# Performance work log

Measured on AMD Instinct MI355X. Metric: run time of the kernel, lower is better.

Reference implementation:

```python
import math
import jax, jax.numpy as jnp
from jax import lax
import numpy as np


D_MODEL = 1024
BATCH = 1
SEQ = 16384
DEPTH = 1
DEC_BATCH = 16
DEC_SEQ = 32
PAST_LEN = 4096

CHUNK = 64
Q_BLOCK = 128
N_MEM = 256
EPS = 1e-6
NEG_INF = -1e30
MLA_HEADS = 8
MLA_Q_RANK = 384
MLA_KV_RANK = 256
MLA_NOPE = 64
MLA_ROPE = 32
MLA_V = 64
MLA_THETA = 10000.0
MLA_SCALE = (MLA_NOPE + MLA_ROPE) ** -0.5
DIFF_HEADS = 8
DIFF_DC = 32
DIFF_V = 2 * DIFF_DC
DIFF_ROT = DIFF_DC // 4
ROPE_THETA = 500000.0
DIFF_SCALE = DIFF_DC ** -0.5
MEM_HEADS = 4
MEM_DH = 128
MEM_SCALE = MEM_DH ** -0.5
D_FF = 4 * D_MODEL
N_BRANCH = 3
DIFF_QK_W = DIFF_HEADS * 2 * DIFF_DC
DIFF_V_W = DIFF_HEADS * DIFF_V
MEM_W = MEM_HEADS * MEM_DH
MLA_O_W = MLA_HEADS * MLA_V
IN_SIZES = (MLA_Q_RANK, MLA_KV_RANK, MLA_ROPE, DIFF_QK_W, DIFF_QK_W, DIFF_V_W, MEM_W)
IN_SPLIT_POINTS = tuple(int(v) for v in np.cumsum(IN_SIZES)[:-1])
IN_WIDTH = int(sum(IN_SIZES))


def rmsnorm(x, g):
    xf = x.astype(jnp.float32)
    y = xf * lax.rsqrt(jnp.mean(xf * xf, axis=-1, keepdims=True) + EPS)
    return (y * g.astype(jnp.float32)).astype(x.dtype)


def rope(x, pos, rot_dim, theta):
    half = rot_dim // 2
    inv = jnp.power(jnp.float32(theta), -jnp.arange(half, dtype=jnp.float32) * (2.0 / rot_dim))
    ang = pos.astype(jnp.float32)[:, None] * inv[None, :]
    shape = (1, pos.shape[0]) + (1,) * (x.ndim - 3) + (half,)
    c = jnp.cos(ang).reshape(shape)
    s = jnp.sin(ang).reshape(shape)
    xf = x.astype(jnp.float32)
    x1 = xf[..., :half]
    x2 = xf[..., half:rot_dim]
    out = jnp.concatenate([x1 * c - x2 * s, x2 * c + x1 * s, xf[..., rot_dim:]], axis=-1)
    return out.astype(x.dtype)


def sweep_queries(fn, q_args, q_pos):
    t = q_pos.shape[0]
    if t <= Q_BLOCK or t % Q_BLOCK != 0:
        return fn(q_args, q_pos)
    nb = t // Q_BLOCK

    def to_blocks(a):
        return jnp.moveaxis(a.reshape((a.shape[0], nb, Q_BLOCK) + a.shape[2:]), 1, 0)

    def from_blocks(o):
        return jnp.moveaxis(o, 0, 1).reshape((o.shape[1], t) + o.shape[3:])

    blocks = jax.tree_util.tree_map(to_blocks, q_args)
    outs = lax.map(lambda bp: fn(bp[0], bp[1]), (blocks, q_pos.reshape(nb, Q_BLOCK)))
    return jax.tree_util.tree_map(from_blocks, outs)


def memory_kv(mem, norm_g, w_k, w_v):
    b, m, _ = mem.shape
    mn = rmsnorm(mem, norm_g)
    k = jnp.einsum('bmd,de->bme', mn, w_k).reshape(b, m, MEM_HEADS, MEM_DH)
    v = jnp.einsum('bmd,de->bme', mn, w_v).reshape(b, m, MEM_HEADS, MEM_DH)
    return k, v


def layer_forward(x, pos, past, mem_k, mem_v, p, lam_init):
    b, t, _ = x.shape
    f32 = jnp.float32
    xn = rmsnorm(x, p['pre_mix_g'])
    proj = jnp.einsum('btd,de->bte', xn, p['w_in'])
    cq, ckv, kr, dq, dk, dv, mq = jnp.split(proj, IN_SPLIT_POINTS, axis=-1)

    q = jnp.einsum('btr,re->bte', rmsnorm(cq, p['mla_q_norm_g']), p['mla_w_uq'])
    q = q.reshape(b, t, MLA_HEADS, MLA_NOPE + MLA_ROPE)
    q_nope = q[..., :MLA_NOPE]
    q_rope = rope(q[..., MLA_NOPE:], pos, MLA_ROPE, MLA_THETA)
    ckv_new = rmsnorm(ckv, p['mla_kv_norm_g'])
    kr_new = rope(kr[:, :, None, :], pos, MLA_ROPE, MLA_THETA)[:, :, 0, :]

    dq = rope(dq.reshape(b, t, DIFF_HEADS, 2, DIFF_DC), pos, DIFF_ROT, ROPE_THETA)
    dk_new = rope(dk.reshape(b, t, DIFF_HEADS, 2, DIFF_DC), pos, DIFF_ROT, ROPE_THETA)
    dk_new = dk_new.reshape(b, t, DIFF_HEADS, DIFF_V)
    dv_new = dv.reshape(b, t, DIFF_HEADS, DIFF_V)

    mq = mq.reshape(b, t, MEM_HEADS, MEM_DH)

    if past is None:
        ckv_all, kr_all, dk_all, dv_all = ckv_new, kr_new, dk_new, dv_new
    else:
        ckv_all = jnp.concatenate([past[0], ckv_new], axis=1)
        kr_all = jnp.concatenate([past[1], kr_new], axis=1)
        dk_all = jnp.concatenate([past[2], dk_new], axis=1)
        dv_all = jnp.concatenate([past[3], dv_new], axis=1)
    s_len = ckv_all.shape[1]
    k_chunk = jnp.arange(s_len, dtype=jnp.int32) // CHUNK
    k_nope = jnp.einsum('bsr,rhn->bshn', ckv_all, p['mla_w_uk'])
    v_mla = jnp.einsum('bsr,rhv->bshv', ckv_all, p['mla_w_uv'])
    dk_all = dk_all.reshape(b, s_len, DIFF_HEADS, 2, DIFF_DC)
    lam = (jnp.exp(jnp.sum(p['diff_lq1'].astype(f32) * p['diff_lk1'].astype(f32)))
           - jnp.exp(jnp.sum(p['diff_lq2'].astype(f32) * p['diff_lk2'].astype(f32)))
           + lam_init)

    def block(qa, q_pos):
        qn, qr, qd, qm = qa
        mask = k_chunk[None, :] <= (q_pos // CHUNK)[:, None]
        s = (jnp.einsum('bthn,bshn->bhts', qn, k_nope)
             + jnp.einsum('bthe,bse->bhts', qr, kr_all)).astype(f32) * MLA_SCALE
        pm = jax.nn.softmax(jnp.where(mask, s, NEG_INF), axis=-1).astype(v_mla.dtype)
        o_a = jnp.einsum('bhts,bshv->bthv', pm, v_mla)
        sd = jnp.einsum('bthcd,bshcd->bchts', qd, dk_all).astype(f32) * DIFF_SCALE
        pd = jax.nn.softmax(jnp.where(mask, sd, NEG_INF), axis=-1)
        a = (pd[:, 0] - lam * pd[:, 1]).astype(dv_all.dtype)
        o_b = jnp.einsum('bhts,bshv->bthv', a, dv_all)
        sm = jnp.einsum('bthd,bmhd->bhtm', qm, mem_k).astype(f32) * MEM_SCALE
        pmem = jax.nn.softmax(sm, axis=-1).astype(mem_v.dtype)
        o_c = jnp.einsum('bhtm,bmhd->bthd', pmem, mem_v)
        return (o_a, o_b, o_c)

    o_a, o_b, o_c = sweep_queries(block, (q_nope, q_rope, dq, mq), pos)
    o_mla = o_a.reshape(b, t, MLA_O_W)
    o_diff = (rmsnorm(o_b, p['diff_subln_g']) * (1.0 - lam_init)).reshape(b, t, DIFF_V_W)
    o_mem = o_c.reshape(b, t, MEM_W)

    gates = jax.nn.sigmoid(jnp.einsum('btd,de->bte', xn, p['w_gate']) + p['b_gate'])
    gates = gates.reshape(b, t, N_BRANCH, D_MODEL)
    merged = (gates[:, :, 0] * jnp.einsum('bte,ed->btd', o_mla, p['w_o_mla'])
              + gates[:, :, 1] * jnp.einsum('bte,ed->btd', o_diff, p['w_o_diff'])
              + gates[:, :, 2] * jnp.einsum('bte,ed->btd', o_mem, p['w_o_mem']))
    mix = jnp.einsum('btd,de->bte', merged, p['w_out'])
    x = x + rmsnorm(mix, p['post_mix_g'])

    h = rmsnorm(x, p['pre_mlp_g'])
    u = jax.nn.relu(jnp.einsum('btd,df->btf', h, p['w_mlp_up']))
    f = jnp.einsum('btf,fd->btd', u * u, p['w_mlp_down'])
    x = x + rmsnorm(f, p['post_mlp_g'])
    return x, (ckv_new, kr_new, dk_new, dv_new)


def setup_inputs(seed: int = 0) -> dict:
    key = jax.random.key(seed)
    keys = list(jax.random.split(key, 40))

    def nrm(shape, scale=1.0):
        return scale * jax.random.normal(keys.pop(), shape, dtype=jnp.float32)

    def gain(n):
        return 1.0 + 0.05 * nrm((DEPTH, n))

    d = D_MODEL
    return {
        'x_prompt': nrm((BATCH, SEQ, d)),
        'x_sample': nrm((DEC_BATCH, DEC_SEQ, d)),
        'cache_mla_ckv': nrm((DEPTH, DEC_BATCH, PAST_LEN, MLA_KV_RANK)),
        'cache_mla_krope': nrm((DEPTH, DEC_BATCH, PAST_LEN, MLA_ROPE)),
        'cache_diff_k': nrm((DEPTH, DEC_BATCH, PAST_LEN, DIFF_HEADS, DIFF_V)),
        'cache_diff_v': nrm((DEPTH, DEC_BATCH, PAST_LEN, DIFF_HEADS, DIFF_V)),
        'cache_mem_k': nrm((DEPTH, DEC_BATCH, N_MEM, MEM_HEADS, MEM_DH)),
        'cache_mem_v': nrm((DEPTH, DEC_BATCH, N_MEM, MEM_HEADS, MEM_DH)),
        'mem_prompt': nrm((BATCH, N_MEM, d)),
        'pre_mix_g': gain(d),
        'w_in': nrm((DEPTH, d, IN_WIDTH), d ** -0.5),
        'mla_q_norm_g': gain(MLA_Q_RANK),
        'mla_w_uq': nrm((DEPTH, MLA_Q_RANK, MLA_HEADS * (MLA_NOPE + MLA_ROPE)), MLA_Q_RANK ** -0.5),
        'mla_kv_norm_g': gain(MLA_KV_RANK),
        'mla_w_uk': nrm((DEPTH, MLA_KV_RANK, MLA_HEADS, MLA_NOPE), MLA_KV_RANK ** -0.5),
        'mla_w_uv': nrm((DEPTH, MLA_KV_RANK, MLA_HEADS, MLA_V), MLA_KV_RANK ** -0.5),
        'diff_lq1': nrm((DEPTH, DIFF_DC), 0.1),
        'diff_lk1': nrm((DEPTH, DIFF_DC), 0.1),
        'diff_lq2': nrm((DEPTH, DIFF_DC), 0.1),
        'diff_lk2': nrm((DEPTH, DIFF_DC), 0.1),
        'diff_subln_g': gain(DIFF_V),
        'mem_norm_g': gain(d),
        'w_mem_k': nrm((DEPTH, d, MEM_W), d ** -0.5),
        'w_mem_v': nrm((DEPTH, d, MEM_W), d ** -0.5),
        'w_o_mla': nrm((DEPTH, MLA_O_W, d), MLA_O_W ** -0.5),
        'w_o_diff': nrm((DEPTH, DIFF_V_W, d), DIFF_V_W ** -0.5),
        'w_o_mem': nrm((DEPTH, MEM_W, d), MEM_W ** -0.5),
        'w_gate': nrm((DEPTH, d, N_BRANCH * d), d ** -0.5),
        'b_gate': nrm((DEPTH, N_BRANCH * d), 0.01),
        'w_out': nrm((DEPTH, d, d), d ** -0.5),
        'post_mix_g': gain(d),
        'pre_mlp_g': gain(d),
        'w_mlp_up': nrm((DEPTH, d, D_FF), d ** -0.5),
        'w_mlp_down': nrm((DEPTH, D_FF, d), D_FF ** -0.5),
        'post_mlp_g': gain(d),
    }


def reference(x_prompt, x_sample, cache_mla_ckv, cache_mla_krope, cache_diff_k, cache_diff_v,
              cache_mem_k, cache_mem_v, mem_prompt, pre_mix_g, w_in, mla_q_norm_g, mla_w_uq,
              mla_kv_norm_g, mla_w_uk, mla_w_uv, diff_lq1, diff_lk1, diff_lq2, diff_lk2,
              diff_subln_g, mem_norm_g, w_mem_k, w_mem_v, w_o_mla, w_o_diff, w_o_mem, w_gate,
              b_gate, w_out, post_mix_g, pre_mlp_g, w_mlp_up, w_mlp_down, post_mlp_g):
    past_len = cache_mla_ckv.shape[2]
    pos_p = jnp.arange(x_prompt.shape[1], dtype=jnp.int32)
    pos_s = past_len + jnp.arange(x_sample.shape[1], dtype=jnp.int32)
    xp, xs = x_prompt, x_sample
    p_ckv, p_kr, p_dk, p_dv, p_mk, p_mv = [], [], [], [], [], []
    s_ckv, s_kr, s_dk, s_dv = [], [], [], []
    for l in range(DEPTH):
        lam_init = 0.8 - 0.6 * math.exp(-0.3 * l)
        p = {
            'pre_mix_g': pre_mix_g[l], 'w_in': w_in[l],
            'mla_q_norm_g': mla_q_norm_g[l], 'mla_w_uq': mla_w_uq[l],
            'mla_kv_norm_g': mla_kv_norm_g[l], 'mla_w_uk': mla_w_uk[l], 'mla_w_uv': mla_w_uv[l],
            'diff_lq1': diff_lq1[l], 'diff_lk1': diff_lk1[l],
            'diff_lq2': diff_lq2[l], 'diff_lk2': diff_lk2[l], 'diff_subln_g': diff_subln_g[l],
            'w_o_mla': w_o_mla[l], 'w_o_diff': w_o_diff[l], 'w_o_mem': w_o_mem[l],
            'w_gate': w_gate[l], 'b_gate': b_gate[l], 'w_out': w_out[l],
            'post_mix_g': post_mix_g[l], 'pre_mlp_g': pre_mlp_g[l],
# ... rest of the reference not shown
```

## Files before the change

kernel.hip:

```cpp
#include <hip/hip_runtime.h>
#include <hip/hip_cooperative_groups.h>
#include <cstdio>
#include <cstdint>
namespace cg = cooperative_groups;
namespace pg8 {
#define PG8_LAS __attribute__((address_space(3)))
typedef unsigned short bf16_t;
typedef short bf16x8 __attribute__((ext_vector_type(8)));
typedef float f32x4 __attribute__((ext_vector_type(4)));
typedef unsigned u32x4 __attribute__((ext_vector_type(4)));
constexpr int BM = 256, BK = 64, HALF = 128, HTB = HALF * BK * 2  , STAGE_BYTES = 8 * HTB, NXCD = 8, WGM = 8;

__host__ __device__ __forceinline__ int lds_byte(int r, int c) { const int st = (r >> 4) * 2 + (c >> 5), rr = r & 15, cc = c & 31, ob = rr * 64 + cc * 2; return st * 1024 + (ob ^ (((ob >> 9) & 1) << 5)); }
__host__ __device__ __forceinline__ void stage_rc(int b, int& R, int& C) { const int st = b / 1024, sb = b % 1024, swz = sb ^ (((sb >> 9) & 1) << 5); R = (st >> 1) * 16 + swz / 64; C = (st & 1) * 32 + (swz % 64) / 2; }
__host__ __device__ __forceinline__ int perm32(int rho) { const int n = rho >> 4, i = rho & 15; return 8 * (i >> 2) + 4 * n + (i & 3); }

struct Unit { int pm, pn; };
struct Gemm { const bf16_t* A; const bf16_t* Bt; int M, N, K; };

struct StaticOrder {
    int nM, nN, nwg, G, c;
    __host__ __device__ void init(int M, int N, int G_, int c_) { nM = M / BM; nN = N / BM; nwg = nM * nN; G = G_; c = c_; }
    __host__ __device__ bool next(int i, Unit& u) const {
        const long L = (long)i * G + c; if (L >= nwg) return false;
        int wgid = (int)L; { const int q = nwg / NXCD, r = nwg % NXCD, xcd = wgid % NXCD, off = wgid / NXCD; wgid = (xcd < r ? xcd * (q + 1) : r * (q + 1) + (xcd - r) * q) + off; }
        const int nig = WGM * nN, gid = wgid / nig, fm = gid * WGM, gsz = (nM - fm) < WGM ? (nM - fm) : WGM;
        u.pm = fm + ((wgid % nig) % gsz); u.pn = (wgid % nig) / gsz; return true;
    }
    __device__ __forceinline__ void a_ready(const Unit&) const {}
    __device__ __forceinline__ void done(const Unit&) const {}
};

__device__ __forceinline__ unsigned cvt_pk_bf16(float lo, float hi) { unsigned r; asm volatile("v_cvt_pk_bf16_f32 %0, %1, %2" : "=v"(r) : "v"(lo), "v"(hi)); return r; }
template <class Epi, class Sched, bool ALIGN_EPI = false, bool SP2 = false>
__device__ __forceinline__ void gemm_phase(PG8_LAS unsigned char* lds, const Gemm g, const Sched& S, const Epi& E) {
    int tid_l = threadIdx.x; asm volatile("" : "+v"(tid_l));
    const int tid = tid_l, wid = __builtin_amdgcn_readfirstlane(tid >> 6), lane = tid & 63, wr = wid >> 2, wc = wid & 3, fr = lane & 15, fq = lane >> 4;
    const int K = g.K, nt = K / BK;
    unsigned voffA[2], voffB[2];
#pragma unroll
    for (int i = 0; i < 2; ++i) { int R, C; stage_rc(tid * 16 + i * 8192, R, C); const int Rb = Epi::PERM ? ((R & ~31) + perm32(R & 31)) : R;
        voffA[i] = (unsigned)(R * K + C) * 2u; voffB[i] = (unsigned)(Rb * K + C) * 2u; }
    const size_t kstep = (size_t)(BK * 2);
    const size_t hstep = (size_t)HALF * K * 2;
    const size_t tstep = 2 * hstep;
    const unsigned ldsw = (unsigned)wid * 1024u;
    const int aoff = lds_byte(wr * 64 + fr, fq * 8), boff = lds_byte(wc * 32 + fr, fq * 8);
#define PG8_SA(b, h) (((b) * 2 + (h)) * HTB)
#define PG8_SB(b, h) ((4 + (b) * 2 + (h)) * HTB)
#define PG8_STAGE(bufoff, gbase, voff) do { _Pragma("unroll") for (int _i = 0; _i < 2; ++_i) \
        __builtin_amdgcn_global_load_lds((const unsigned*)((const char*)(gbase) + (voff)[_i]), (PG8_LAS unsigned*)(lds + (bufoff) + ldsw + _i * 8192), 16, 0, 0); } while (0)
#define PG8_LDA(dst, b, h) do { _Pragma("unroll") for (int m = 0; m < 4; ++m) _Pragma("unroll") for (int k = 0; k < 2; ++k) dst[m][k] = *(const PG8_LAS bf16x8*)(lds + PG8_SA(b, h) + aoff + m * 2048 + k * 1024); } while (0)
#define PG8_LDB(dst, b, h) do { _Pragma("unroll") for (int n = 0; n < 2; ++n) _Pragma("unroll") for (int k = 0; k < 2; ++k) dst[n][k] = *(const PG8_LAS bf16x8*)(lds + PG8_SB(b, h) + boff + n * 2048 + k * 1024); } while (0)
#define PG8_MMA(ai, bj, At, Bt) do { __builtin_amdgcn_s_setprio(1); _Pragma("unroll") for (int m = 0; m < 4; ++m) _Pragma("unroll") for (int n = 0; n < 2; ++n) _Pragma("unroll") for (int k = 0; k < 2; ++k) \
        acc[ai][bj][m][n] = __builtin_amdgcn_mfma_f32_16x16x32_bf16(Bt[n][k], At[m][k], acc[ai][bj][m][n], 0, 0, 0); __builtin_amdgcn_s_setprio(0); } while (0)
#define PG8_WAIT_V(n) asm volatile("s_waitcnt vmcnt(" #n ")" ::: "memory")
#define PG8_WAIT_L(n) asm volatile("s_waitcnt lgkmcnt(" #n ")" ::: "memory")
#define PG8_BAR __builtin_amdgcn_s_barrier()
#define PG8_SCHED __builtin_amdgcn_sched_barrier(0)
    Unit cur, nxt; int ui = 0;
    if (!S.next(0, cur)) return;
    f32x4 acc[2][2][4][2];
#pragma unroll
    for (int a = 0; a < 2; ++a)
#pragma unroll
        for (int b = 0; b < 2; ++b)
#pragma unroll
            for (int m = 0; m < 4; ++m)
#pragma unroll
                for (int n = 0; n < 2; ++n) acc[a][b][m][n] = (f32x4){0.f, 0.f, 0.f, 0.f};
    bf16x8 At[4][2], B0[2][2], B1[2][2];
    const char* cA = (const char*)g.A + (size_t)cur.pm * tstep; const char* cB = (const char*)g.Bt + (size_t)cur.pn * tstep;
    S.a_ready(cur);
    if constexpr (SP2) {
        PG8_STAGE(PG8_SB(0, 0), cB, voffB); PG8_STAGE(PG8_SB(0, 1), cB + hstep, voffB); PG8_STAGE(PG8_SA(0, 0), cA, voffA); PG8_STAGE(PG8_SA(0, 1), cA + hstep, voffA);
        if (wr == 1) PG8_BAR;
        PG8_WAIT_V(2); PG8_BAR;
        PG8_STAGE(PG8_SB(1, 0), cB + kstep, voffB); PG8_STAGE(PG8_SA(1, 0), cA + kstep, voffA); PG8_STAGE(PG8_SB(1, 1), cB + hstep + kstep, voffB);
        PG8_WAIT_V(6); PG8_BAR;
    } else {
        PG8_STAGE(PG8_SB(0, 0), cB, voffB); PG8_STAGE(PG8_SA(0, 0), cA, voffA); PG8_STAGE(PG8_SB(0, 1), cB + hstep, voffB); PG8_STAGE(PG8_SA(0, 1), cA + hstep, voffA);
        if (wr == 1) PG8_BAR;
        PG8_WAIT_V(4); PG8_BAR;
        PG8_STAGE(PG8_SB(1, 0), cB + kstep, voffB); PG8_STAGE(PG8_SA(1, 0), cA + kstep, voffA); PG8_STAGE(PG8_SB(1, 1), cB + hstep + kstep, voffB);
        PG8_WAIT_V(6); PG8_BAR;
    }
    for (;;) {
        const bool has_next = S.next(ui + 1, nxt);
        const char* nA = has_next ? (const char*)g.A + (size_t)nxt.pm * tstep : cA; const char* nB = has_next ? (const char*)g.Bt + (size_t)nxt.pn * tstep : cB;
        _Pragma("unroll 1") for (int t = 0; t < nt; t += 2) {
            const bool last = (t == nt - 2);
            const char* a1 = cA + (size_t)(t + 1) * kstep;
            const char* a2 = last ? nA : cA + (size_t)(t + 2) * kstep; const char* b2 = last ? nB : cB + (size_t)(t + 2) * kstep;
            const char* a3 = a2 + kstep; const char* b3 = b2 + kstep;
            if (last && has_next) S.a_ready(nxt);
            if constexpr (SP2) {
            PG8_LDB(B0, 0, 0); PG8_LDB(B1, 0, 1); PG8_SCHED; PG8_LDA(At, 0, 0); PG8_STAGE(PG8_SA(1, 1), a1 + hstep, voffA);
            PG8_WAIT_V(8); PG8_WAIT_L(0); PG8_BAR; PG8_MMA(0, 0, At, B0); PG8_MMA(0, 1, At, B1); PG8_BAR; PG8_SCHED;
            PG8_LDA(At, 0, 1); PG8_STAGE(PG8_SB(0, 0), b2, voffB); PG8_STAGE(PG8_SB(0, 1), b2 + hstep, voffB); PG8_STAGE(PG8_SA(0, 0), a2, voffA);
            PG8_WAIT_V(8); PG8_WAIT_L(0); PG8_BAR; PG8_MMA(1, 0, At, B0); PG8_MMA(1, 1, At, B1); PG8_BAR; PG8_SCHED;
            PG8_LDB(B0, 1, 0); PG8_LDB(B1, 1, 1); PG8_SCHED; PG8_LDA(At, 1, 0); PG8_STAGE(PG8_SA(0, 1), a2 + hstep, voffA);
            PG8_WAIT_V(8); PG8_WAIT_L(0); PG8_BAR; PG8_MMA(0, 0, At, B0); PG8_MMA(0, 1, At, B1); PG8_BAR; PG8_SCHED;
            PG8_LDA(At, 1, 1); PG8_STAGE(PG8_SB(1, 0), b3, voffB); PG8_STAGE(PG8_SB(1, 1), b3 + hstep, voffB); PG8_STAGE(PG8_SA(1, 0), a3, voffA);
            PG8_WAIT_V(8); PG8_WAIT_L(0); PG8_BAR; PG8_MMA(1, 0, At, B0); PG8_MMA(1, 1, At, B1); PG8_BAR; PG8_SCHED;
            } else {
            PG8_LDB(B0, 0, 0); PG8_SCHED; PG8_LDA(At, 0, 0); PG8_STAGE(PG8_SA(1, 1), a1 + hstep, voffA);
            PG8_WAIT_L(8); PG8_BAR; PG8_WAIT_L(0); PG8_MMA(0, 0, At, B0); PG8_BAR; PG8_SCHED;
            PG8_LDB(B1, 0, 1); PG8_STAGE(PG8_SB(0, 0), b2, voffB);
            PG8_BAR; PG8_WAIT_L(0); PG8_MMA(0, 1, At, B1); PG8_BAR;
            PG8_LDA(At, 0, 1); PG8_STAGE(PG8_SA(0, 0), a2, voffA);
            PG8_BAR; PG8_WAIT_L(0); PG8_MMA(1, 0, At, B0); PG8_BAR; PG8_SCHED;
            PG8_STAGE(PG8_SB(0, 1), b2 + hstep, voffB);
// ... 91 lines not shown
constexpr size_t W_DN = W_UP + (size_t)4096 * 1024 * 2;
constexpr size_t W_END = W_DN + (size_t)1024 * 4096 * 2;
static_assert(W_END <= 44 * MiB, "weights");
constexpr size_t WS_G = 44 * MiB;
constexpr size_t WS_MIX = 44 * MiB;
constexpr size_t WS_DQ = 148 * MiB;
constexpr size_t WS_MQ = 165 * MiB;
constexpr size_t WS_QM = 182 * MiB;
constexpr size_t WS_DKP = 208 * MiB;
constexpr size_t WS_DVP = 225 * MiB;
constexpr size_t WS_KR = 242 * MiB;
constexpr size_t WS_MK = 248 * MiB;
constexpr size_t WS_MV = 253 * MiB;
constexpr size_t WS_LAT = 258 * MiB;
constexpr size_t WS_CQN = 299 * MiB;
constexpr size_t WS_OA = 258 * MiB;
constexpr size_t WS_XN = 312 * MiB;
constexpr size_t WS_CQ = 346 * MiB;
constexpr size_t WS_KN = 312 * MiB;
constexpr size_t WS_VM = 393 * MiB;
constexpr size_t WS_MRG = 348 * MiB;
constexpr size_t WS_MRGB = 416 * MiB;
constexpr size_t WS_U = 348 * MiB;
constexpr size_t WS_END = 480 * MiB;
static_assert(WS_KR + (size_t)MKROWS * 32 * 2 <= WS_MK && WS_LAT + (size_t)MKROWS * 256 * 2 <= WS_CQN && WS_CQN + (size_t)MROWS * 384 * 2 <= WS_XN, "ws map 1");
static_assert(WS_OA + (size_t)3 * MROWS * 512 * 2 <= WS_XN && WS_XN + (size_t)MROWS * 1024 * 2 <= WS_CQ && WS_KN + (size_t)MKROWS * 512 * 2 <= WS_VM, "ws map 2");
static_assert(WS_VM + (size_t)MKROWS * 512 * 2 <= WS_END && WS_MRG + (size_t)MROWS * 1024 * 4 <= WS_MRGB && WS_U + (size_t)MROWS * 4096 * 2 <= WS_END, "ws map 3");
static_assert(WS_G + (size_t)MROWS * 3072 * 2 <= WS_DQ && WS_QM + (size_t)MROWS * 768 * 2 <= WS_DKP && WS_MK + (size_t)17 * 256 * 512 * 2 <= WS_MV && WS_MV + (size_t)17 * 256 * 512 * 2 <= WS_LAT, "ws map 4");

DI unsigned pk2(float lo, float hi) { f32x2 v = {lo, hi}; bf16x2_t b = __builtin_convertvector(v, bf16x2_t); return __builtin_bit_cast(unsigned, b); }
DI u32x4 pk8(f32x4 a, f32x4 b) { u32x4 w; w.x = pk2(a[0], a[1]); w.y = pk2(a[2], a[3]); w.z = pk2(b[0], b[1]); w.w = pk2(b[2], b[3]); return w; }
DI float bf_lo(unsigned u) { return __uint_as_float(u << 16); }
DI float bf_hi(unsigned u) { return __uint_as_float(u & 0xffff0000u); }
DI float wave_sum(float v) {
#pragma unroll
    for (int o = 1; o < 64; o <<= 1) v += __shfl_xor(v, o);
    return v;
}
DI int row_pos(int row) { return row < SEQ ? row : PAST + ((row - SEQ) & 31); }
DI int row_krow(int row) { if (row < SEQ) return row; const int rs = row - SEQ; return SEQ + (rs >> 5) * SKEYS + PAST + (rs & 31); }
DI float* out_row(float* out, int row, size_t offP, size_t offS, int W) { return row < SEQ ? out + offP + (size_t)row * W : out + offS + (size_t)(row - SEQ) * W; }

#define EPI_ROWS_BEGIN _Pragma("unroll") for (int ai = 0; ai < 2; ++ai) _Pragma("unroll") for (int m = 0; m < 4; ++m) { int row = row0 + ai * 128 + m * 16; asm volatile("" : "+v"(row)); f32x4 v0 = acc[ai][bj][m][0], v1 = acc[ai][bj][m][1];
#define EPI_ROWS_END asm volatile("" ::: "memory"); }

#ifndef TST_GATE
#define TST_GATE 1
// ... 176 lines not shown
                float* p = O + (size_t)row * ldc + c; *(f32x4*)p = v0; *(f32x4*)(p + 4) = v1;
            EPI_ROWS_END
        }
    }
};

struct EpiUp {
    static constexpr bool PERM = true, AFTER_DRAIN = false;
    bf16* U;
    DI void operator()(const f32x4 (&acc)[2][2][4][2], const pg8::Unit& u, int wr, int wc, int fr, int fq) const {
        const int row0 = u.pm * 256 + wr * 64 + fr;
#pragma unroll
        for (int bj = 0; bj < 2; ++bj) {
            const int c = u.pn * 256 + bj * 128 + wc * 32 + 8 * fq;
            EPI_ROWS_BEGIN
#pragma unroll
                for (int e = 0; e < 4; ++e) { const float a = fmaxf(v0[e], 0.f), b = fmaxf(v1[e], 0.f); v0[e] = a * a; v1[e] = b * b; }
                *(u32x4*)(U + (size_t)row * DFF + c) = pk8(v0, v1);
            EPI_ROWS_END
        }
    }
};

struct Chunk { u32x4 a, b; };
template <bool F32> DI void ld_chunk(Chunk& c, const void* base, size_t eoff, bool valid) {
    c.a = (u32x4){0u, 0u, 0u, 0u}; c.b = (u32x4){0u, 0u, 0u, 0u};
    if (valid) {
        if (F32) { const __attribute__((address_space(1))) float* p = (const __attribute__((address_space(1))) float*)base + eoff; c.a = *(const __attribute__((address_space(1))) u32x4*)p; c.b = *(const __attribute__((address_space(1))) u32x4*)(p + 4); }
        else { c.a = *(const __attribute__((address_space(1))) u32x4*)((const __attribute__((address_space(1))) bf16*)base + eoff); }
    }
}
#define GASP __attribute__((address_space(1)))
template <bool F32> DI void ld_chunk2(Chunk& c, const GASP unsigned char* p, bool valid) {
    c.a = (u32x4){0u, 0u, 0u, 0u}; c.b = (u32x4){0u, 0u, 0u, 0u};
    if (valid) { c.a = *(const GASP u32x4*)p; if (F32) c.b = *(const GASP u32x4*)(p + 16); }
}
template <bool F32> DI u32x4 cvt_chunk(const Chunk& c) {
    if (!F32) return c.a;
    u32x4 w;
    w.x = pk2(__uint_as_float(c.a.x), __uint_as_float(c.a.y)); w.y = pk2(__uint_as_float(c.a.z), __uint_as_float(c.a.w));
    w.z = pk2(__uint_as_float(c.b.x), __uint_as_float(c.b.y)); w.w = pk2(__uint_as_float(c.b.z), __uint_as_float(c.b.w));
    return w;
}
typedef short v4i16_t __attribute__((ext_vector_type(4)));
DI s16x4 vtr(const LAS unsigned char* p) { return __builtin_bit_cast(s16x4, __builtin_amdgcn_ds_read_tr16_b64_v4i16((LAS v4i16_t*)p)); }
DI bf16x8 pack8(const f32x16& s, int b) {
// ... 16 lines not shown
    int tid = tid_in; asm volatile("" : "+v"(tid));
    constexpr int NS = (MODE == 1) ? 2 : 1;
    constexpr int DQK = (MODE == 0) ? 96 : (MODE == 1 ? 64 : 128);
    constexpr int DV = (MODE == 2) ? 128 : 64;
    constexpr int NKS = DQK / 16, NDB = DV / 32;
    constexpr int KSTR = DQK * 2 + 16, VSTR = DV * 2 + 16, KBY = 64 * KSTR, VBY = 64 * VSTR;
    constexpr int KC = (MODE == 0) ? 64 : DQK, KCH = KC / 8, NKJ = KC / 64, VCH = DV / 8, NVJ = DV / 64;
    constexpr bool PREF = (MODE != 2);
    constexpr int NDH = 1;
    constexpr bool PVA = (MODE != 1);
    constexpr float THR = 8.f;
    const int lane = tid & 63, wave = __builtin_amdgcn_readfirstlane(tid >> 6), r = lane & 31, h = lane >> 5;
    const int NT = (a.nkeys + 63) >> 6;
    int lim = a.limbase + (wave >> 1); if (lim > NT - 1) lim = NT - 1;
    const bool active = wave * 32 < a.nq;
    const int ntw = active ? lim + 1 : 0;
    const bool late = wave >= 4;
    bf16x8 qf[NKS];
#pragma unroll
    for (int s = 0; s < NKS; ++s) {
        qf[s] = (bf16x8){0, 0, 0, 0, 0, 0, 0, 0};
        if (active) qf[s] = *(const bf16x8*)(a.Q + (size_t)(a.qrow0 + wave * 32 + r) * a.ldq + 16 * s + 8 * h);
    }
    float mrun[NS], lrun[NS]; f32x16 o[NS][NDB]; f32x16 sA, sB; bf16x8 pf[NS][2][2];
#pragma unroll
    for (int c = 0; c < NS; ++c) { mrun[c] = -1e30f; lrun[c] = 0.f;
#pragma unroll
        for (int i = 0; i < 16; ++i) { sA[i] = 0.f; sB[i] = 0.f; }
#pragma unroll
        for (int x = 0; x < 4; ++x) pf[c][x >> 1][x & 1] = (bf16x8){0, 0, 0, 0, 0, 0, 0, 0};
#pragma unroll
        for (int d = 0; d < NDB; ++d)
#pragma unroll
            for (int i = 0; i < 16; ++i) o[c][d][i] = 0.f; }
    Chunk ck[NKJ], cr, cv[NVJ];
    constexpr int ESZ = F32 ? 4 : 2;
    int koff_[NKJ], krw_[NKJ], voff_[NVJ], vrw_[NVJ];
#pragma unroll
    for (int j = 0; j < NKJ; ++j) { const int q_ = tid + 512 * j; krw_[j] = q_ / KCH; koff_[j] = (krw_[j] * 512 + (q_ % KCH) * 8) * ESZ; }
#pragma unroll
    for (int j = 0; j < NVJ; ++j) { const int q_ = tid + 512 * j; vrw_[j] = q_ / VCH; voff_[j] = (vrw_[j] * 512 + (q_ % VCH) * 8) * ESZ; }
    cr.a = (u32x4){0u, 0u, 0u, 0u}; cr.b = cr.a;
    const int qq = (lane & 15) >> 2, pp = lane & 3, blk = (lane >> 4) & 1;
    const int kroff = r * KSTR + h * 16, vroff = (4 * h + qq) * VSTR + (16 * blk + 4 * pp) * 2;
#define AT_LOAD(t) do { const int kv0_ = (t) * 64; const bool fs_ = kv0_ < a.nsplit; const size_t tb_ = (size_t)(fs_ ? kv0_ : kv0_ - a.nsplit) * 512; \
        const GASP unsigned char* kbs_ = (const GASP unsigned char*)(fs_ ? a.Ka : a.Kb) + tb_ * ESZ; const GASP unsigned char* vbs_ = (const GASP unsigned char*)(fs_ ? a.Va : a.Vb) + tb_ * ESZ; \
        _Pragma("unroll") for (int j = 0; j < NKJ; ++j) ld_chunk2<F32>(ck[j], kbs_ + koff_[j], kv0_ + krw_[j] < a.nkeys); \
        if (MODE == 0) { if (tid < 256) ld_chunk2<false>(cr, (const GASP unsigned char*)a.Kr + (size_t)kv0_ * 64 + (size_t)((tid >> 2) * 64 + (tid & 3) * 16), kv0_ + (tid >> 2) < a.nkeys); } \
        _Pragma("unroll") for (int j = 0; j < NVJ; ++j) ld_chunk2<F32>(cv[j], vbs_ + voff_[j], kv0_ + vrw_[j] < a.nkeys); } while (0)
#define AT_COMMIT(t) do { LAS unsigned char* kb_ = lds + ((t) % 3) * KBY; LAS unsigned char* vb_ = lds + 3 * KBY + ((t) & 3) * VBY; \
        _Pragma("unroll") for (int j = 0; j < NKJ; ++j) { const int q_ = tid + 512 * j, rw_ = q_ / KCH, ch_ = q_ % KCH; *(LAS u32x4*)(kb_ + rw_ * KSTR + ch_ * 16) = cvt_chunk<F32>(ck[j]); } \
        if (MODE == 0) { if (tid < 256) { const int rw_ = tid >> 2, ch_ = tid & 3; *(LAS u32x4*)(kb_ + rw_ * KSTR + 128 + ch_ * 16) = cr.a; } } \
        _Pragma("unroll") for (int j = 0; j < NVJ; ++j) { const int q_ = tid + 512 * j, rw_ = q_ / VCH, ch_ = q_ % VCH; *(LAS u32x4*)(vb_ + rw_ * VSTR + ch_ * 16) = cvt_chunk<F32>(cv[j]); } } while (0)
#define AT_QKC(tt, c) do { const LAS unsigned char* kp_ = lds + (((tt) % 3) * KBY + kroff); const bool halft_ = (a.nkeys - (tt) * 64) <= 32; \
        f32x16 s0_, s1_; \
        _Pragma("unroll") for (int i = 0; i < 16; ++i) { s0_[i] = 0.f; s1_[i] = 0.f; } \
        constexpr int KSN_ = (MODE == 1) ? 2 : NKS; constexpr int KBT_ = (KSN_ > 4) ? ((KSN_ % 4 == 0) ? 4 : 3) : KSN_; \
        _Pragma("unroll") for (int kb0 = 0; kb0 < KSN_; kb0 += KBT_) { \
            bf16x8 kf_[2 * KBT_]; \
            _Pragma("unroll") for (int ks = 0; ks < KBT_; ++ks) { const int kk = ((MODE == 1) ? 2 * (c) : 0) + kb0 + ks; \
                kf_[2 * ks] = *(const LAS bf16x8*)(kp_ + kk * 32); kf_[2 * ks + 1] = *(const LAS bf16x8*)(kp_ + 32 * KSTR + kk * 32); } \
            __builtin_amdgcn_sched_barrier(0); \
            _Pragma("unroll") for (int ks = 0; ks < KBT_; ++ks) { const int kk = ((MODE == 1) ? 2 * (c) : 0) + kb0 + ks; \
                s0_ = __builtin_amdgcn_mfma_f32_32x32x16_bf16(kf_[2 * ks], qf[kk], s0_, 0, 0, 0); \
                s1_ = __builtin_amdgcn_mfma_f32_32x32x16_bf16(kf_[2 * ks + 1], qf[kk], s1_, 0, 0, 0); } \
            __builtin_amdgcn_sched_barrier(0); } \
        if (halft_) { _Pragma("unroll") for (int i = 0; i < 16; ++i) s1_[i] = -1e30f; } \
        sA = s0_; sB = s1_; } while (0)
#define AT_SM(c) do { \
        float mx = fmaxf(sA[0], sB[0]); \
        _Pragma("unroll") for (int i = 1; i < 16; ++i) mx = fmaxf(fmaxf(sA[i], sB[i]), mx); \
        mx = fmaxf(mx, __shfl_xor(mx, 32)); \
        if (__any(mx > mrun[c] + THR)) { \
            const float mn = fmaxf(mrun[c], mx); const float al = __builtin_amdgcn_exp2f(mrun[c] - mn); mrun[c] = mn; lrun[c] *= al; \
            _Pragma("unroll") for (int d = 0; d < NDB; ++d) _Pragma("unroll") for (int i = 0; i < 16; ++i) o[c][d][i] *= al; } \
        const float mm = mrun[c]; float ps = 0.f; \
        _Pragma("unroll") for (int i = 0; i < 16; ++i) { sA[i] = __builtin_amdgcn_exp2f(sA[i] - mm); sB[i] = __builtin_amdgcn_exp2f(sB[i] - mm); ps += sA[i] + sB[i]; } \
        lrun[c] += ps; \
        pf[c][0][0] = pack8(sA, 0); pf[c][0][1] = pack8(sA, 8); pf[c][1][0] = pack8(sB, 0); pf[c][1][1] = pack8(sB, 8); } while (0)
#define AT_VRD(tt, d0) do { const LAS unsigned char* vp0_ = lds + (3 * KBY + ((tt) & 3) * VBY + vroff); \
        _Pragma("unroll") for (int dd = 0; dd < NDH; ++dd) _Pragma("unroll") for (int kb = 0; kb < 2; ++kb) _Pragma("unroll") for (int sp = 0; sp < 2; ++sp) { \
            const LAS unsigned char* vp = vp0_ + ((kb * 32 + sp * 16) * VSTR + ((d0) + dd) * 64); \
            vlo_[dd * 4 + kb * 2 + sp] = vtr(vp); vhi_[dd * 4 + kb * 2 + sp] = vtr(vp + 8 * VSTR); } } while (0)
#define AT_PVM(d0) do { _Pragma("unroll") for (int dd = 0; dd < NDH; ++dd) _Pragma("unroll") for (int kb = 0; kb < 2; ++kb) _Pragma("unroll") for (int sp = 0; sp < 2; ++sp) { \
            const s16x4 lo = vlo_[dd * 4 + kb * 2 + sp], hi = vhi_[dd * 4 + kb * 2 + sp]; \
            const bf16x8 vf = (bf16x8){lo[0], lo[1], lo[2], lo[3], hi[0], hi[1], hi[2], hi[3]}; \
            _Pragma("unroll") for (int c = 0; c < NS; ++c) o[c][(d0) + dd] = __builtin_amdgcn_mfma_f32_32x32x16_bf16(vf, pf[c][kb][sp], o[c][(d0) + dd], 0, 0, 0); } } while (0)
#define AT_PHA(tt) do { AT_QKC(tt, 0); if (MODE == 1) { AT_SM(0); } } while (0)
#define AT_PHB(tt) do { s16x4 vlo_[NDH * 4], vhi_[NDH * 4]; \
        AT_VRD(tt, 0); \
        __builtin_amdgcn_sched_barrier(0); \
        if (MODE == 1) { AT_QKC(tt, 1); AT_SM(NS - 1); } else { AT_SM(0); } \
        __builtin_amdgcn_sched_barrier(0); \
        AT_PVM(0); \
        _Pragma("unroll") for (int d0 = NDH; d0 < NDB; d0 += NDH) { __builtin_amdgcn_sched_barrier(0); AT_VRD(tt, d0); __builtin_amdgcn_sched_barrier(0); AT_PVM(d0); } } while (0)
#define AT_BAR() asm volatile("s_waitcnt lgkmcnt(0)\n\ts_barrier" ::: "memory")
    AT_LOAD(0); AT_COMMIT(0);
    if (NT > 1) { AT_LOAD(1); AT_COMMIT(1); }
    AT_BAR();
    if (late) AT_BAR();
    for (int t = 0; t < NT; ++t) {
        if (PREF && t + 2 < NT) AT_LOAD(t + 2);
        if (PVA) {
            const bool pvok = t >= 1 && t - 1 < ntw;
            s16x4 vlo_[NDH * 4], vhi_[NDH * 4];
            if (pvok) AT_VRD(t - 1, 0);
            __builtin_amdgcn_sched_barrier(0);
            if (t < ntw) AT_QKC(t, 0);
            if (pvok) { AT_PVM(0);
#pragma unroll
                for (int d0 = NDH; d0 < NDB; d0 += NDH) { __builtin_amdgcn_sched_barrier(0); AT_VRD(t - 1, d0); __builtin_amdgcn_sched_barrier(0); AT_PVM(d0); } }
        } else { if (t < ntw) AT_PHA(t); }
        AT_BAR();
        if (t < ntw) { if (PVA) { AT_SM(0); } else { AT_PHB(t); } }
        if (t + 2 < NT) { if (!PREF) AT_LOAD(t + 2); AT_COMMIT(t + 2); }
        AT_BAR();
    }
    if (PVA && ntw == NT && ntw > 0) {
        s16x4 vlo_[NDH * 4], vhi_[NDH * 4];
#pragma unroll
        for (int d0 = 0; d0 < NDB; d0 += NDH) { AT_VRD(NT - 1, d0); __builtin_amdgcn_sched_barrier(0); AT_PVM(d0); __builtin_amdgcn_sched_barrier(0); }
    }
    if (!late) AT_BAR();
    AT_BAR();
#undef AT_LOAD
#undef AT_COMMIT
#undef AT_QKC
#undef AT_SM
#undef AT_PHA
#undef AT_PHB
#undef AT_VRD
#undef AT_PVM
#undef AT_BAR
    if (active) {
        const int qi = wave * 32 + r;
        float inv[NS];
#pragma unroll
// ... 364 lines not shown
            AU_INIT(a)
            a.nkeys = NMEM; a.ldq = 512;
            if (it < 256) { const int qb = it >> 2, hm = it & 3; a.qrow0 = qb * 256; a.nq = 256; a.Q = MQ + hm * 128; a.Ka = MKB + hm * 128; a.Va = MVB + hm * 128; a.O = O_MEM + hm * 128; }
            else { const int jj = it - 256, b = jj >> 2, hm = jj & 3; a.qrow0 = SEQ + b * 32; a.nq = 32; a.Q = MQ + hm * 128;
                a.Ka = MKB + (size_t)(1 + b) * NMEM * 512 + hm * 128; a.Va = MVB + (size_t)(1 + b) * NMEM * 512 + hm * 128; a.O = O_MEM + hm * 128; }
            attn_unit<2, false>(lds, a, tid);
        }
#undef AU_INIT
    }
    SEAM(4);

    if (IN(5)) REPS(5) {
        const bf16* WOM = (const bf16*)(ws + W_OM);
        { pg8::Gemm g{OA, WOM, MROWS, 1024, 512}; pg8::StaticOrder S; S.init(MROWS, 1024, G, bid); EpiMerge<0> E{GB, MRG, MRGB};
          pg8::gemm_phase<EpiMerge<0>, pg8::StaticOrder, true, true>(lds, g, S, E); }
        { pg8::Gemm g{OA + (size_t)MROWS * 512, WOM + (size_t)1024 * 512, MROWS, 1024, 512}; pg8::StaticOrder S; S.init(MROWS, 1024, G, bid); EpiMerge<1> E{GB, MRG, MRGB};
          pg8::gemm_phase<EpiMerge<1>, pg8::StaticOrder, true, true>(lds, g, S, E); }
        { pg8::Gemm g{OA + (size_t)2 * MROWS * 512, WOM + (size_t)2048 * 512, MROWS, 1024, 512}; pg8::StaticOrder S; S.init(MROWS, 1024, G, bid); EpiMerge<2> E{GB, MRG, MRGB};
          pg8::gemm_phase<EpiMerge<2>, pg8::StaticOrder, true, true>(lds, g, S, E); }
    }
    SEAM(5);

    if (IN(6)) REPS(6) {
        pg8::Gemm g{MRGB, (const bf16*)(ws + W_OUT), MROWS, 1024, 1024}; pg8::StaticOrder S; S.init(MROWS, 1024, G, bid); EpiF32 E{MIX, 1024};
        pg8::gemm_phase<EpiF32, pg8::StaticOrder, true, true>(lds, g, S, E);
    }
    SEAM(6);

    if (IN(7)) REPS(7) {
        PHASE_IDS
        for (int row = gw; row < MROWS; row += NGW) {
            const float* xr = row < SEQ ? INP(0) + (size_t)row * DM : INP(1) + (size_t)(row - SEQ) * DM;
            const f32x4* mr = (const f32x4*)(MIX + (size_t)row * DM) + lane;
            f32x4 v[4]; float s = 0.f;
#pragma unroll
            for (int j = 0; j < 4; ++j) { v[j] = mr[64 * j]; s += (v[j].x * v[j].x + v[j].y * v[j].y) + (v[j].z * v[j].z + v[j].w * v[j].w); }
            const float rstd = rsqrtf(wave_sum(s) * (1.f / 1024.f) + EPSN);
            float s2 = 0.f;
#pragma unroll
            for (int j = 0; j < 4; ++j) { const f32x4 gg = *((const f32x4*)INP(30) + lane + 64 * j); const f32x4 xx = *((const f32x4*)xr + lane + 64 * j);
                v[j].x = xx.x + v[j].x * rstd * gg.x; v[j].y = xx.y + v[j].y * rstd * gg.y; v[j].z = xx.z + v[j].z * rstd * gg.z; v[j].w = xx.w + v[j].w * rstd * gg.w;
                s2 += (v[j].x * v[j].x + v[j].y * v[j].y) + (v[j].z * v[j].z + v[j].w * v[j].w);
                *((f32x4*)(out + O_Y + (size_t)row * DM) + lane + 64 * j) = v[j]; }
            const float rstd2 = rsqrtf(wave_sum(s2) * (1.f / 1024.f) + EPSN);
#pragma unroll
            for (int j = 0; j < 4; ++j) { const f32x4 gg = *((const f32x4*)INP(31) + lane + 64 * j);
                u32x2 w; w.x = pk2(v[j].x * rstd2 * gg.x, v[j].y * rstd2 * gg.y); w.y = pk2(v[j].z * rstd2 * gg.z, v[j].w * rstd2 * gg.w);
                *((u32x2*)(XN + (size_t)row * DM) + lane + 64 * j) = w; }
        }
    }
    SEAM(7);

    if (IN(8)) REPS(8) {
        pg8::Gemm g{XN, (const bf16*)(ws + W_UP), MROWS, DFF, 1024}; pg8::StaticOrder S; S.init(MROWS, DFF, G, bid); EpiUp E{UB};
        pg8::gemm_phase<EpiUp, pg8::StaticOrder, true, true>(lds, g, S, E);
    }
    SEAM(8);

    if (IN(9)) REPS(9) {
        pg8::Gemm g{UB, (const bf16*)(ws + W_DN), MROWS, 1024, DFF}; pg8::StaticOrder S; S.init(MROWS, 1024, G, bid); EpiF32 E{MIX, 1024};
        pg8::gemm_phase<EpiF32, pg8::StaticOrder, true, true>(lds, g, S, E);
    }
    SEAM(9);

    if (IN(10)) {
        PHASE_IDS
        for (int row = gw; row < MROWS; row += NGW) {
            const f32x4* fr_ = (const f32x4*)(MIX + (size_t)row * DM) + lane;
            f32x4 v[4]; float s = 0.f;
#pragma unroll
            for (int j = 0; j < 4; ++j) { v[j] = fr_[64 * j]; s += (v[j].x * v[j].x + v[j].y * v[j].y) + (v[j].z * v[j].z + v[j].w * v[j].w); }
            const float rstd = rsqrtf(wave_sum(s) * (1.f / 1024.f) + EPSN);
#pragma unroll
            for (int j = 0; j < 4; ++j) { const f32x4 gg = *((const f32x4*)INP(34) + lane + 64 * j); f32x4* yp = (f32x4*)(out + O_Y + (size_t)row * DM) + lane + 64 * j; const f32x4 xx = *yp;
                f32x4 y; y.x = xx.x + v[j].x * rstd * gg.x; y.y = xx.y + v[j].y * rstd * gg.y; y.z = xx.z + v[j].z * rstd * gg.z; y.w = xx.w + v[j].w * rstd * gg.w; *yp = y; }
        }
    }
#undef IN
#undef SEAM
}

#ifndef MK_N_LAUNCHES
#define MK_N_LAUNCHES 1
#endif

extern "C" void kernel_launch(void* const* d_in, const int* in_sizes, int n_in, void* d_out, int out_size, void* d_ws, size_t ws_size, hipStream_t stream) {
    static int grid = 0;
    if (grid == 0) {
        if (n_in != 35 || out_size != (int)O_END || ws_size < WS_END) { fprintf(stderr, "kernel_launch: unexpected shapes: n_in %d out %d ws %zu\n", n_in, out_size, ws_size); grid = -1; return; }
        int dev = 0, cus = 0, per_cu = 0;
        hipGetDevice(&dev); hipDeviceGetAttribute(&cus, hipDeviceAttributeMultiprocessorCount, dev);
        if (hipFuncSetAttribute((const void*)fwd_kernel, hipFuncAttributeMaxDynamicSharedMemorySize, LDS_BYTES) != hipSuccess) { fprintf(stderr, "kernel_launch: hipFuncSetAttribute failed\n"); grid = -1; return; }
        hipOccupancyMaxActiveBlocksPerMultiprocessor(&per_cu, (const void*)fwd_kernel, 512, LDS_BYTES);
        (void)hipGetLastError();
// ... 17 lines not shown
```

Baseline: 2.490 ms.

## Split-K the decode-row tail of out/down GEMMs and fold softmax max into score init

The out-projection and MLP down-projection GEMMs now run the prompt rows as before, while the 512 decode rows are split along K (8 and 16 slices) across extra work units writing fp32 partials to a new workspace region. The following RMSNorm phases sum those partials. This is meant to fill the grid better on the otherwise thin tail of 2 row-tiles. Separately, the attention softmax seeds the QK accumulators with the negated running max, so the subtraction happens inside the MFMA and the first tile skips the rescale check. This costs extra partial-buffer traffic and workspace, and changes the online-softmax numerics slightly.

```diff
diff --git a/kernel.hip b/kernel.hip
--- a/kernel.hip
+++ b/kernel.hip
@@ -15,8 +15,8 @@
 __host__ __device__ __forceinline__ void stage_rc(int b, int& R, int& C) { const int st = b / 1024, sb = b % 1024, swz = sb ^ (((sb >> 9) & 1) << 5); R = (st >> 1) * 16 + swz / 64; C = (st & 1) * 32 + (swz % 64) / 2; }
 __host__ __device__ __forceinline__ int perm32(int rho) { const int n = rho >> 4, i = rho & 15; return 8 * (i >> 2) + 4 * n + (i & 3); }
 
-struct Unit { int pm, pn; };
-struct Gemm { const bf16_t* A; const bf16_t* Bt; int M, N, K; };
+struct Unit { int pm, pn, kofs; };
+struct Gemm { const bf16_t* A; const bf16_t* Bt; int M, N, K, KL; };
 
 struct StaticOrder {
     int nM, nN, nwg, G, c;
@@ -25,7 +25,7 @@
         const long L = (long)i * G + c; if (L >= nwg) return false;
         int wgid = (int)L; { const int q = nwg / NXCD, r = nwg % NXCD, xcd = wgid % NXCD, off = wgid / NXCD; wgid = (xcd < r ? xcd * (q + 1) : r * (q + 1) + (xcd - r) * q) + off; }
         const int nig = WGM * nN, gid = wgid / nig, fm = gid * WGM, gsz = (nM - fm) < WGM ? (nM - fm) : WGM;
-        u.pm = fm + ((wgid % nig) % gsz); u.pn = (wgid % nig) / gsz; return true;
+        u.pm = fm + ((wgid % nig) % gsz); u.pn = (wgid % nig) / gsz; u.kofs = 0; return true;
     }
     __device__ __forceinline__ void a_ready(const Unit&) const {}
     __device__ __forceinline__ void done(const Unit&) const {}
@@ -36,7 +36,7 @@
 __device__ __forceinline__ void gemm_phase(PG8_LAS unsigned char* lds, const Gemm g, const Sched& S, const Epi& E) {
     int tid_l = threadIdx.x; asm volatile("" : "+v"(tid_l));
     const int tid = tid_l, wid = __builtin_amdgcn_readfirstlane(tid >> 6), lane = tid & 63, wr = wid >> 2, wc = wid & 3, fr = lane & 15, fq = lane >> 4;
-    const int K = g.K, nt = K / BK;
+    const int K = g.K, nt = (g.KL ? g.KL : K) / BK;
     unsigned voffA[2], voffB[2];
 #pragma unroll
     for (int i = 0; i < 2; ++i) { int R, C; stage_rc(tid * 16 + i * 8192, R, C); const int Rb = Epi::PERM ? ((R & ~31) + perm32(R & 31)) : R;
@@ -70,7 +70,7 @@
 #pragma unroll
                 for (int n = 0; n < 2; ++n) acc[a][b][m][n] = (f32x4){0.f, 0.f, 0.f, 0.f};
     bf16x8 At[4][2], B0[2][2], B1[2][2];
-    const char* cA = (const char*)g.A + (size_t)cur.pm * tstep; const char* cB = (const char*)g.Bt + (size_t)cur.pn * tstep;
+    const char* cA = (const char*)g.A + (size_t)cur.pm * tstep + (size_t)cur.kofs * 2; const char* cB = (const char*)g.Bt + (size_t)cur.pn * tstep + (size_t)cur.kofs * 2;
     S.a_ready(cur);
     if constexpr (SP2) {
         PG8_STAGE(PG8_SB(0, 0), cB, voffB); PG8_STAGE(PG8_SB(0, 1), cB + hstep, voffB); PG8_STAGE(PG8_SA(0, 0), cA, voffA); PG8_STAGE(PG8_SA(0, 1), cA + hstep, voffA);
@@ -87,7 +87,7 @@
     }
     for (;;) {
         const bool has_next = S.next(ui + 1, nxt);
-        const char* nA = has_next ? (const char*)g.A + (size_t)nxt.pm * tstep : cA; const char* nB = has_next ? (const char*)g.Bt + (size_t)nxt.pn * tstep : cB;
+        const char* nA = has_next ? (const char*)g.A + (size_t)nxt.pm * tstep + (size_t)nxt.kofs * 2 : cA; const char* nB = has_next ? (const char*)g.Bt + (size_t)nxt.pn * tstep + (size_t)nxt.kofs * 2 : cB;
         _Pragma("unroll 1") for (int t = 0; t < nt; t += 2) {
             const bool last = (t == nt - 2);
             const char* a1 = cA + (size_t)(t + 1) * kstep;
@@ -225,7 +225,8 @@
 constexpr size_t WS_MRG = 348 * MiB;
 constexpr size_t WS_MRGB = 416 * MiB;
 constexpr size_t WS_U = 348 * MiB;
-constexpr size_t WS_END = 480 * MiB;
+constexpr size_t WS_PART = 480 * MiB;
+constexpr size_t WS_END = 512 * MiB;
 static_assert(WS_KR + (size_t)MKROWS * 32 * 2 <= WS_MK && WS_LAT + (size_t)MKROWS * 256 * 2 <= WS_CQN && WS_CQN + (size_t)MROWS * 384 * 2 <= WS_XN, "ws map 1");
 static_assert(WS_OA + (size_t)3 * MROWS * 512 * 2 <= WS_XN && WS_XN + (size_t)MROWS * 1024 * 2 <= WS_CQ && WS_KN + (size_t)MKROWS * 512 * 2 <= WS_VM, "ws map 2");
 static_assert(WS_VM + (size_t)MKROWS * 512 * 2 <= WS_END && WS_MRG + (size_t)MROWS * 1024 * 4 <= WS_MRGB && WS_U + (size_t)MROWS * 4096 * 2 <= WS_END, "ws map 3");
@@ -448,6 +449,27 @@
     }
 };
 
+struct PieceOrder {
+    int S, KL, G, c;
+    DI bool next(int i, pg8::Unit& u) const { const int L = i * G + c; if (L >= 8 * S) return false; const int tile = L / S, sl = L % S; u.pm = 64 + (tile >> 2); u.pn = tile & 3; u.kofs = sl * KL; return true; }
+    DI void a_ready(const pg8::Unit&) const {}
+    DI void done(const pg8::Unit&) const {}
+};
+struct EpiPart {
+    static constexpr bool PERM = true, AFTER_DRAIN = false;
+    float* P; int KSH;
+    DI void operator()(const f32x4 (&acc)[2][2][4][2], const pg8::Unit& u, int wr, int wc, int fr, int fq) const {
+        const int row0 = (u.pm - 64) * 256 + wr * 64 + fr; float* base = P + (size_t)(u.kofs >> KSH) * (512 * 1024);
+#pragma unroll
+        for (int bj = 0; bj < 2; ++bj) {
+            const int c = u.pn * 256 + bj * 128 + wc * 32 + 8 * fq;
+            EPI_ROWS_BEGIN
+                float* p = base + (size_t)row * 1024 + c; *(f32x4*)p = v0; *(f32x4*)(p + 4) = v1;
+            EPI_ROWS_END
+        }
+    }
+};
+
 struct Chunk { u32x4 a, b; };
 template <bool F32> DI void ld_chunk(Chunk& c, const void* base, size_t eoff, bool valid) {
     c.a = (u32x4){0u, 0u, 0u, 0u}; c.b = (u32x4){0u, 0u, 0u, 0u};
@@ -510,11 +532,11 @@
         qf[s] = (bf16x8){0, 0, 0, 0, 0, 0, 0, 0};
         if (active) qf[s] = *(const bf16x8*)(a.Q + (size_t)(a.qrow0 + wave * 32 + r) * a.ldq + 16 * s + 8 * h);
     }
-    float mrun[NS], lrun[NS]; f32x16 o[NS][NDB]; f32x16 sA, sB; bf16x8 pf[NS][2][2];
-#pragma unroll
-    for (int c = 0; c < NS; ++c) { mrun[c] = -1e30f; lrun[c] = 0.f;
-#pragma unroll
-        for (int i = 0; i < 16; ++i) { sA[i] = 0.f; sB[i] = 0.f; }
+    float mrun[NS], lrun[NS]; f32x16 o[NS][NDB]; f32x16 sA, sB; f32x16 negm[NS]; bf16x8 pf[NS][2][2];
+#pragma unroll
+    for (int c = 0; c < NS; ++c) { mrun[c] = 0.f; lrun[c] = 0.f;
+#pragma unroll
+        for (int i = 0; i < 16; ++i) { sA[i] = 0.f; sB[i] = 0.f; negm[c][i] = 0.f; }
 #pragma unroll
         for (int x = 0; x < 4; ++x) pf[c][x >> 1][x & 1] = (bf16x8){0, 0, 0, 0, 0, 0, 0, 0};
 #pragma unroll
@@ -541,8 +563,7 @@
         if (MODE == 0) { if (tid < 256) { const int rw_ = tid >> 2, ch_ = tid & 3; *(LAS u32x4*)(kb_ + rw_ * KSTR + 128 + ch_ * 16) = cr.a; } } \
         _Pragma("unroll") for (int j = 0; j < NVJ; ++j) { const int q_ = tid + 512 * j, rw_ = q_ / VCH, ch_ = q_ % VCH; *(LAS u32x4*)(vb_ + rw_ * VSTR + ch_ * 16) = cvt_chunk<F32>(cv[j]); } } while (0)
 #define AT_QKC(tt, c) do { const LAS unsigned char* kp_ = lds + (((tt) % 3) * KBY + kroff); const bool halft_ = (a.nkeys - (tt) * 64) <= 32; \
-        f32x16 s0_, s1_; \
-        _Pragma("unroll") for (int i = 0; i < 16; ++i) { s0_[i] = 0.f; s1_[i] = 0.f; } \
+        f32x16 s0_ = negm[c], s1_ = negm[c];     \
         constexpr int KSN_ = (MODE == 1) ? 2 : NKS; constexpr int KBT_ = (KSN_ > 4) ? ((KSN_ % 4 == 0) ? 4 : 3) : KSN_; \
         _Pragma("unroll") for (int kb0 = 0; kb0 < KSN_; kb0 += KBT_) { \
             bf16x8 kf_[2 * KBT_]; \
@@ -555,15 +576,20 @@
             __builtin_amdgcn_sched_barrier(0); } \
         if (halft_) { _Pragma("unroll") for (int i = 0; i < 16; ++i) s1_[i] = -1e30f; } \
         sA = s0_; sB = s1_; } while (0)
-#define AT_SM(c) do { \
+#define AT_SM(tt, c) do { \
         float mx = fmaxf(sA[0], sB[0]); \
         _Pragma("unroll") for (int i = 1; i < 16; ++i) mx = fmaxf(fmaxf(sA[i], sB[i]), mx); \
         mx = fmaxf(mx, __shfl_xor(mx, 32)); \
-        if (__any(mx > mrun[c] + THR)) { \
-            const float mn = fmaxf(mrun[c], mx); const float al = __builtin_amdgcn_exp2f(mrun[c] - mn); mrun[c] = mn; lrun[c] *= al; \
-            _Pragma("unroll") for (int d = 0; d < NDB; ++d) _Pragma("unroll") for (int i = 0; i < 16; ++i) o[c][d][i] *= al; } \
-        const float mm = mrun[c]; float ps = 0.f; \
-        _Pragma("unroll") for (int i = 0; i < 16; ++i) { sA[i] = __builtin_amdgcn_exp2f(sA[i] - mm); sB[i] = __builtin_amdgcn_exp2f(sB[i] - mm); ps += sA[i] + sB[i]; } \
+        if ((tt) == 0) {     \
+            mrun[c] = mx; \
+            _Pragma("unroll") for (int i = 0; i < 16; ++i) { sA[i] -= mx; sB[i] -= mx; negm[c][i] = -mx; } \
+        } else if (__any(mx > THR)) {     \
+            const float dl = fmaxf(mx, 0.f); const float al = __builtin_amdgcn_exp2f(-dl); mrun[c] += dl; lrun[c] *= al; \
+            _Pragma("unroll") for (int d = 0; d < NDB; ++d) _Pragma("unroll") for (int i = 0; i < 16; ++i) o[c][d][i] *= al; \
+            const float nm = -mrun[c]; \
+            _Pragma("unroll") for (int i = 0; i < 16; ++i) { sA[i] -= dl; sB[i] -= dl; negm[c][i] = nm; } } \
+        float ps = 0.f; \
+        _Pragma("unroll") for (int i = 0; i < 16; ++i) { sA[i] = __builtin_amdgcn_exp2f(sA[i]); sB[i] = __builtin_amdgcn_exp2f(sB[i]); ps += sA[i] + sB[i]; } \
         lrun[c] += ps; \
         pf[c][0][0] = pack8(sA, 0); pf[c][0][1] = pack8(sA, 8); pf[c][1][0] = pack8(sB, 0); pf[c][1][1] = pack8(sB, 8); } while (0)
 #define AT_VRD(tt, d0) do { const LAS unsigned char* vp0_ = lds + (3 * KBY + ((tt) & 3) * VBY + vroff); \
@@ -574,11 +600,11 @@
             const s16x4 lo = vlo_[dd * 4 + kb * 2 + sp], hi = vhi_[dd * 4 + kb * 2 + sp]; \
             const bf16x8 vf = (bf16x8){lo[0], lo[1], lo[2], lo[3], hi[0], hi[1], hi[2], hi[3]}; \
             _Pragma("unroll") for (int c = 0; c < NS; ++c) o[c][(d0) + dd] = __builtin_amdgcn_mfma_f32_32x32x16_bf16(vf, pf[c][kb][sp], o[c][(d0) + dd], 0, 0, 0); } } while (0)
-#define AT_PHA(tt) do { AT_QKC(tt, 0); if (MODE == 1) { AT_SM(0); } } while (0)
+#define AT_PHA(tt) do { AT_QKC(tt, 0); if (MODE == 1) { AT_SM(tt, 0); } } while (0)
 #define AT_PHB(tt) do { s16x4 vlo_[NDH * 4], vhi_[NDH * 4]; \
         AT_VRD(tt, 0); \
         __builtin_amdgcn_sched_barrier(0); \
-        if (MODE == 1) { AT_QKC(tt, 1); AT_SM(NS - 1); } else { AT_SM(0); } \
+        if (MODE == 1) { AT_QKC(tt, 1); AT_SM(tt, NS - 1); } else { AT_SM(tt, 0); } \
         __builtin_amdgcn_sched_barrier(0); \
         AT_PVM(0); \
         _Pragma("unroll") for (int d0 = NDH; d0 < NDB; d0 += NDH) { __builtin_amdgcn_sched_barrier(0); AT_VRD(tt, d0); __builtin_amdgcn_sched_barrier(0); AT_PVM(d0); } } while (0)
@@ -600,7 +626,7 @@
                 for (int d0 = NDH; d0 < NDB; d0 += NDH) { __builtin_amdgcn_sched_barrier(0); AT_VRD(t - 1, d0); __builtin_amdgcn_sched_barrier(0); AT_PVM(d0); } }
         } else { if (t < ntw) AT_PHA(t); }
         AT_BAR();
-        if (t < ntw) { if (PVA) { AT_SM(0); } else { AT_PHB(t); } }
+        if (t < ntw) { if (PVA) { AT_SM(t, 0); } else { AT_PHB(t); } }
         if (t + 2 < NT) { if (!PREF) AT_LOAD(t + 2); AT_COMMIT(t + 2); }
         AT_BAR();
     }
@@ -1011,8 +1037,11 @@
     SEAM(5);
 
     if (IN(6)) REPS(6) {
-        pg8::Gemm g{MRGB, (const bf16*)(ws + W_OUT), MROWS, 1024, 1024}; pg8::StaticOrder S; S.init(MROWS, 1024, G, bid); EpiF32 E{MIX, 1024};
-        pg8::gemm_phase<EpiF32, pg8::StaticOrder, true, true>(lds, g, S, E);
+        { pg8::Gemm g{MRGB, (const bf16*)(ws + W_OUT), SEQ, 1024, 1024, 0}; pg8::StaticOrder S; S.init(SEQ, 1024, G, bid); EpiF32 E{MIX, 1024};
+          pg8::gemm_phase<EpiF32, pg8::StaticOrder, true, true>(lds, g, S, E); }
+        { int kl = 128; asm volatile("" : "+s"(kl));
+          pg8::Gemm g{MRGB, (const bf16*)(ws + W_OUT), MROWS, 1024, 1024, kl}; PieceOrder S{8, kl, G, (bid + 96) % G}; EpiPart E{(float*)(ws + WS_PART), 7};
+          pg8::gemm_phase<EpiPart, PieceOrder, true, true>(lds, g, S, E); }
     }
     SEAM(6);
 
@@ -1023,7 +1052,12 @@
             const f32x4* mr = (const f32x4*)(MIX + (size_t)row * DM) + lane;
             f32x4 v[4]; float s = 0.f;
 #pragma unroll
-            for (int j = 0; j < 4; ++j) { v[j] = mr[64 * j]; s += (v[j].x * v[j].x + v[j].y * v[j].y) + (v[j].z * v[j].z + v[j].w * v[j].w); }
+            for (int j = 0; j < 4; ++j) {
+                if (row < SEQ) v[j] = mr[64 * j];
+                else { const f32x4* pr = (const f32x4*)((const float*)(ws + WS_PART) + (size_t)(row - SEQ) * DM) + lane + 64 * j; v[j] = pr[0];
+#pragma unroll
+                    for (int sl = 1; sl < 8; ++sl) v[j] += pr[(size_t)sl * (512 * 1024 / 4)]; }
+                s += (v[j].x * v[j].x + v[j].y * v[j].y) + (v[j].z * v[j].z + v[j].w * v[j].w); }
             const float rstd = rsqrtf(wave_sum(s) * (1.f / 1024.f) + EPSN);
             float s2 = 0.f;
 #pragma unroll
@@ -1047,8 +1081,10 @@
     SEAM(8);
 
     if (IN(9)) REPS(9) {
-        pg8::Gemm g{UB, (const bf16*)(ws + W_DN), MROWS, 1024, DFF}; pg8::StaticOrder S; S.init(MROWS, 1024, G, bid); EpiF32 E{MIX, 1024};
-        pg8::gemm_phase<EpiF32, pg8::StaticOrder, true, true>(lds, g, S, E);
+        { pg8::Gemm g{UB, (const bf16*)(ws + W_DN), SEQ, 1024, DFF, 0}; pg8::StaticOrder S; S.init(SEQ, 1024, G, bid); EpiF32 E{MIX, 1024};
+          pg8::gemm_phase<EpiF32, pg8::StaticOrder, true, true>(lds, g, S, E); }
+        { pg8::Gemm g{UB, (const bf16*)(ws + W_DN), MROWS, 1024, DFF, 256}; PieceOrder S{16, 256, G, bid}; EpiPart E{(float*)(ws + WS_PART), 8};
+          pg8::gemm_phase<EpiPart, PieceOrder, true, true>(lds, g, S, E); }
     }
     SEAM(9);
 
@@ -1058,7 +1094,12 @@
             const f32x4* fr_ = (const f32x4*)(MIX + (size_t)row * DM) + lane;
             f32x4 v[4]; float s = 0.f;
 #pragma unroll
-            for (int j = 0; j < 4; ++j) { v[j] = fr_[64 * j]; s += (v[j].x * v[j].x + v[j].y * v[j].y) + (v[j].z * v[j].z + v[j].w * v[j].w); }
+            for (int j = 0; j < 4; ++j) {
+                if (row < SEQ) v[j] = fr_[64 * j];
+                else { const f32x4* pr = (const f32x4*)((const float*)(ws + WS_PART) + (size_t)(row - SEQ) * DM) + lane + 64 * j; v[j] = pr[0];
+#pragma unroll
+                    for (int sl = 1; sl < 16; ++sl) v[j] += pr[(size_t)sl * (512 * 1024 / 4)]; }
+                s += (v[j].x * v[j].x + v[j].y * v[j].y) + (v[j].z * v[j].z + v[j].w * v[j].w); }
             const float rstd = rsqrtf(wave_sum(s) * (1.f / 1024.f) + EPSN);
 #pragma unroll
             for (int j = 0; j < 4; ++j) { const f32x4 gg = *((const f32x4*)INP(34) + lane + 64 * j); f32x4* yp = (f32x4*)(out + O_Y + (size_t)row * DM) + lane + 64 * j; const f32x4 xx = *yp;
```

Result: faster. 2.329 ms (-6.5%).
